# Kernel optimization log

Hardware: AMD Instinct MI355X
Metric: run time of the kernel (lower is better)

Reference implementation:

```python
import jax, jax.numpy as jnp
from jax import lax
import numpy as np

D_MODEL = 2048
BATCH = 4
SEQ = 2048
DEPTH = 2

GRID_W = 64
CTX_LEN = 256
HEAD_DIM = 128
NA_HEADS = 6
MLA_HEADS = 5
RET_HEADS = 5
NA_WIDTH = NA_HEADS * HEAD_DIM
MLA_WIDTH = MLA_HEADS * HEAD_DIM
RET_WIDTH = RET_HEADS * HEAD_DIM
MIX_WIDTH = NA_WIDTH + MLA_WIDTH + RET_WIDTH
NA_WIN_R = 8
NA_WIN_C = 16
NA_QB = 16
NA_BAND = 2 * NA_WIN_C
MLA_Q_RANK = 512
MLA_KV_RANK = 512
MLA_NOPE = 128
MLA_ROPE = 64
MLA_V = 128
RET_CHUNK = 128
RET_DK = HEAD_DIM
D_FF = 5632
CONV_W = 3
ROPE_BASE = 10000.0
Q_BLOCK = 128
LN_EPS = 1e-5
RMS_EPS = 1e-6
NEG_INF = -1e30
DEEPNORM_ALPHA = (2 * DEPTH) ** 0.25
DEEPNORM_BETA = (8 * DEPTH) ** -0.25
IN_SPLITS = (NA_WIDTH, NA_WIDTH, NA_WIDTH, MLA_Q_RANK, MLA_KV_RANK, MLA_ROPE, RET_WIDTH, RET_WIDTH, RET_WIDTH, RET_WIDTH)
IN_WIDTH = sum(IN_SPLITS)


def layer_norm(x, g, b):
    xf = x.astype(jnp.float32)
    mu = xf.mean(-1, keepdims=True)
    var = jnp.square(xf - mu).mean(-1, keepdims=True)
    return ((xf - mu) * lax.rsqrt(var + LN_EPS) * g + b).astype(x.dtype)


def rms_norm(x, g):
    xf = x.astype(jnp.float32)
    return (xf * lax.rsqrt(jnp.square(xf).mean(-1, keepdims=True) + RMS_EPS) * g).astype(x.dtype)


def head_norm(x):
    xf = x.astype(jnp.float32)
    mu = xf.mean(-1, keepdims=True)
    var = jnp.square(xf - mu).mean(-1, keepdims=True)
    return ((xf - mu) * lax.rsqrt(var + LN_EPS)).astype(x.dtype)


def modulate(x, shift, scale):
    return x * (1.0 + scale) + shift


def split_heads(a, h):
    return a.reshape(a.shape[:-1] + (h, a.shape[-1] // h))


def split_cols(p):
    return jnp.split(p, [int(i) for i in np.cumsum(IN_SPLITS)[:-1]], axis=-1)


def axial_rope_tables(T, rot_dim):
    t = jnp.arange(T)
    row = (t // GRID_W).astype(jnp.float32)
    col = (t % GRID_W).astype(jnp.float32)
    nf = rot_dim // 4
    inv = ROPE_BASE ** (-jnp.arange(nf, dtype=jnp.float32) / nf)
    ar = row[:, None] * inv[None]
    ac = col[:, None] * inv[None]
    ang = jnp.concatenate([ar, ar, ac, ac], -1)
    return jnp.cos(ang), jnp.sin(ang)


def apply_rope(x, cos, sin):
    shape = (x.shape[1],) + (1,) * (x.ndim - 3) + (x.shape[-1],)
    cos = cos.reshape(shape)
    sin = sin.reshape(shape)
    half = x.shape[-1] // 2
    nf = half // 2

    def rot_half(y):
        return jnp.concatenate([-y[..., nf:], y[..., :nf]], -1)

    x_rot = jnp.concatenate([rot_half(x[..., :half]), rot_half(x[..., half:])], -1)
    return (x * cos + x_rot * sin).astype(x.dtype)


def dense_attention(q, k, v):
    B, Tq, H, dk = q.shape
    nb = Tq // Q_BLOCK
    scale = dk ** -0.5
    qb = q.reshape(B, nb, Q_BLOCK, H, dk).transpose(1, 0, 2, 3, 4)

    def block(q_blk):
        s = jnp.einsum('bqhd,bkhd->bhqk', q_blk, k).astype(jnp.float32) * scale
        p = jax.nn.softmax(s, axis=-1).astype(v.dtype)
        return jnp.einsum('bhqk,bkhd->bqhd', p, v)

    out = lax.map(block, qb)
    return out.transpose(1, 0, 2, 3, 4).reshape(B, Tq, H, v.shape[-1])


def neighborhood_attention(q, k, v, kc, vc, rpb):
    B, T, H, d = q.shape
    rows = T // GRID_W
    kr = min(NA_WIN_R, rows)
    ncb = GRID_W // NA_QB
    scale = d ** -0.5
    q_col = np.arange(GRID_W).reshape(ncb, NA_QB)
    col_start = np.clip(q_col - NA_WIN_C // 2, 0, GRID_W - NA_WIN_C)
    band_start = np.minimum(col_start[:, 0], GRID_W - NA_BAND)
    key_col = band_start[:, None] + np.arange(NA_BAND)[None]
    in_win = (key_col[:, None, :] >= col_start[..., None]) & (key_col[:, None, :] < col_start[..., None] + NA_WIN_C)
    dc_idx = np.clip(key_col[:, None, :] - q_col[..., None] + NA_WIN_C - 1, 0, 2 * NA_WIN_C - 2)
    mask = in_win[:, :, None, :]
    kg = k.reshape(B, rows, GRID_W, H, d)
    vg = v.reshape(B, rows, GRID_W, H, d)
    qg = q.reshape(B, rows, ncb, NA_QB, H, d).transpose(1, 0, 2, 3, 4, 5)
    n_loc = kr * NA_BAND

    def row_block(args):
        r, q_r = args
        r0 = jnp.clip(r - kr // 2, 0, rows - kr)
        k_r = lax.dynamic_slice_in_dim(kg, r0, kr, axis=1)[:, :, key_col]
        v_r = lax.dynamic_slice_in_dim(vg, r0, kr, axis=1)[:, :, key_col]
        dr_idx = r0 + jnp.arange(kr) - r + NA_WIN_R - 1
        bias = rpb[:, dr_idx[None, None, :, None], dc_idx[:, :, None, :]]
        s_loc = jnp.einsum('bjqhd,bkjchd->bhjqkc', q_r, k_r).astype(jnp.float32) * scale + bias.astype(jnp.float32)
        s_loc = jnp.where(mask, s_loc, NEG_INF)
        s_ctx = jnp.einsum('bjqhd,bnhd->bhjqn', q_r, kc).astype(jnp.float32) * scale
        s = jnp.concatenate([s_loc.reshape(B, H, ncb, NA_QB, n_loc), s_ctx], -1)
        p = jax.nn.softmax(s, axis=-1).astype(v.dtype)
        p_loc = p[..., :n_loc].reshape(B, H, ncb, NA_QB, kr, NA_BAND)
        out = jnp.einsum('bhjqkc,bkjchd->bjqhd', p_loc, v_r) + jnp.einsum('bhjqn,bnhd->bjqhd', p[..., n_loc:], vc)
        return out.reshape(B, GRID_W, H, d)

    out = lax.map(row_block, (jnp.arange(rows), qg))
    return out.transpose(1, 0, 2, 3, 4).reshape(B, T, H, d)


def mla_q(cq, g_q, w_uq, rope):
    q = split_heads(rms_norm(cq, g_q) @ w_uq, MLA_HEADS)
    q_nope, q_pe = q[..., :MLA_NOPE], q[..., MLA_NOPE:]
    if rope is not None:
        q_pe = apply_rope(q_pe, *rope)
    return jnp.concatenate([q_nope, q_pe], -1)


def mla_kv(ckv, kpe, g_kv, w_ukv, rope):
    kv = split_heads(rms_norm(ckv, g_kv) @ w_ukv, MLA_HEADS)
    k_nope, v = kv[..., :MLA_NOPE], kv[..., MLA_NOPE:]
    if rope is not None:
        kpe = apply_rope(kpe, *rope)
    kpe = jnp.broadcast_to(kpe[:, :, None, :], k_nope.shape[:-1] + (MLA_ROPE,))
    return jnp.concatenate([k_nope, kpe], -1), v


def retention_chunked(q, k, v, log_gamma, s0):
    B, T, H, _ = q.shape
    dv = v.shape[-1]
    L = RET_CHUNK
    n = T // L

    def chunks(a):
        return a.astype(jnp.float32).reshape(B, n, L, H, a.shape[-1]).transpose(1, 0, 3, 2, 4)

    pos = jnp.arange(L, dtype=jnp.float32)
    diff = pos[:, None] - pos[None, :]
    decay = jnp.where(diff >= 0, jnp.exp(jnp.maximum(diff, 0.0)[None] * log_gamma[:, None, None]), 0.0)
    q_dec = jnp.exp((pos + 1.0)[None] * log_gamma[:, None])[:, :, None]
    k_dec = jnp.exp((L - 1.0 - pos)[None] * log_gamma[:, None])[:, :, None]
    chunk_dec = jnp.exp(L * log_gamma)[:, None, None]

    def step(state, qkv):
        qi, ki, vi = qkv
        inner = jnp.einsum('bhlm,bhme->bhle', jnp.einsum('bhld,bhmd->bhlm', qi, ki) * decay, vi)
        cross = jnp.einsum('bhld,bhde->bhle', qi * q_dec, state)
        state = chunk_dec * state + jnp.einsum('bhld,bhle->bhde', ki * k_dec, vi)
        return state, inner + cross

    _, out = lax.scan(step, s0.astype(jnp.float32), (chunks(q), chunks(k), chunks(v)))
    return out.transpose(1, 0, 3, 2, 4).reshape(B, T, H, dv).astype(v.dtype)


def retention_final_state(k, v, log_gamma, reverse):
    C = k.shape[1]
    pos = jnp.arange(C, dtype=jnp.float32)
    steps = pos if reverse else (C - 1.0 - pos)
    w = jnp.exp(steps[None, :] * log_gamma[:, None])
    return jnp.einsum('bmhd,bmhe,hm->bhde', k.astype(jnp.float32), v.astype(jnp.float32), w)


def bidir_retention(q, k, v, lg_f, lg_b, s_f, s_b):
    flip = lambda a: jnp.flip(a, axis=1)
    o_f = retention_chunked(q, k, v, lg_f, s_f)
    o_b = flip(retention_chunked(flip(q), flip(k), flip(v), lg_b, s_b))
    return o_f + o_b


def conv_glu(h, w_up, conv_w, conv_b, w_down):
    T = h.shape[1]
    a, u = jnp.split(h @ w_up, 2, axis=-1)
    pad = CONV_W // 2
    ap = jnp.pad(a, ((0, 0), (pad, pad), (0, 0)))
    acc = conv_b
    for i in range(CONV_W):
        acc = acc + ap[:, i:i + T] * conv_w[i]
    return (jax.nn.silu(acc) * u) @ w_down


def setup_inputs(seed: int = 0) -> dict:
    key = jax.random.key(seed)
    ks = jax.random.split(key, 24)
    f32 = jnp.float32
    D = D_MODEL

    def normal(k, shape, scale):
        return jax.random.normal(k, shape, f32) * scale

    return {
        "x": normal(ks[0], (BATCH, SEQ, D), 1.0),
        "c": normal(ks[1], (BATCH, D), 1.0),
        "ctx": normal(ks[2], (BATCH, CTX_LEN, D), 1.0),
        "c_ctx": normal(ks[3], (D,), 1.0),
        "w_ada": normal(ks[4], (DEPTH, D, 6 * D), 0.5 * D ** -0.5),
        "b_ada": normal(ks[5], (DEPTH, 6 * D), 0.02),
        "w_in": normal(ks[6], (DEPTH, D, IN_WIDTH), D ** -0.5),
        "mla_q_norm": 1.0 + normal(ks[7], (DEPTH, MLA_Q_RANK), 0.02),
        "mla_kv_norm": 1.0 + normal(ks[8], (DEPTH, MLA_KV_RANK), 0.02),
        "w_uq": normal(ks[9], (DEPTH, MLA_Q_RANK, MLA_HEADS * (MLA_NOPE + MLA_ROPE)), MLA_Q_RANK ** -0.5),
        "w_ukv": normal(ks[10], (DEPTH, MLA_KV_RANK, MLA_HEADS * (MLA_NOPE + MLA_V)), MLA_KV_RANK ** -0.5),
        "na_rpb": normal(ks[11], (DEPTH, NA_HEADS, 2 * NA_WIN_R - 1, 2 * NA_WIN_C - 1), 0.02),
        "ret_decay": -5.0 - jnp.arange(RET_HEADS, dtype=f32) + normal(ks[12], (DEPTH, 2, RET_HEADS), 0.1),
        "w_o": normal(ks[13], (DEPTH, MIX_WIDTH, D), DEEPNORM_BETA * MIX_WIDTH ** -0.5),
        "ln1_g": 1.0 + normal(ks[14], (DEPTH, D), 0.02),
        "ln1_b": normal(ks[15], (DEPTH, D), 0.02),
        "w_up": normal(ks[16], (DEPTH, D, 2 * D_FF), D ** -0.5),
        "conv_w": normal(ks[17], (DEPTH, CONV_W, D_FF), CONV_W ** -0.5),
        "conv_b": normal(ks[18], (DEPTH, D_FF), 0.02),
        "w_down": normal(ks[19], (DEPTH, D_FF, D), DEEPNORM_BETA * D_FF ** -0.5),
        "ln2_g": 1.0 + normal(ks[20], (DEPTH, D), 0.02),
        "ln2_b": normal(ks[21], (DEPTH, D), 0.02),
    }


def reference(x, c, ctx, c_ctx, w_ada, b_ada, w_in, mla_q_norm, mla_kv_norm, w_uq, w_ukv, na_rpb, ret_decay,
              w_o, ln1_g, ln1_b, w_up, conv_w, conv_b, w_down, ln2_g, ln2_b):
    B, T, _ = x.shape
    rope_pe = axial_rope_tables(T, MLA_ROPE)
    rope_ret = axial_rope_tables(T, RET_DK)
    silu_c = jax.nn.silu(c)
    silu_cc = jax.nn.silu(c_ctx)
    ret_scale = RET_DK ** -0.5
# ... rest of the reference not shown
```

## Files before the change

### kernel.hip

```cpp
#include <hip/hip_runtime.h>
#include <hip/hip_cooperative_groups.h>
#include <cstdio>
namespace cg = cooperative_groups;

#define LAS __attribute__((address_space(3)))
#define DI __device__ __forceinline__
typedef unsigned short bf16_t;
typedef short bf16x8 __attribute__((ext_vector_type(8)));
typedef float f32x4 __attribute__((ext_vector_type(4)));
typedef float f32x2 __attribute__((ext_vector_type(2)));
typedef unsigned u32x2 __attribute__((ext_vector_type(2)));
typedef unsigned u32x4 __attribute__((ext_vector_type(4)));

constexpr int DM = 2048, TL = 2048, CL = 256, RB = 2304, MR = 9216;
constexpr int INW = 5952, INP = 6144, DFF = 5632;
constexpr int C_NAQ = 0, C_NAK = 768, C_NAV = 1536, C_CQ = 2304, C_CKV = 2816, C_KPE = 3328, C_RQ = 3392, C_RK = 4032, C_RV = 4672, C_RG = 5312;
constexpr float ALPHA = 1.4142135623730951f;

constexpr size_t al(size_t x) { return (x + 255) & ~(size_t)255; }
constexpr size_t WS_CTL = 0;
constexpr size_t CTL_BYTES = 32768;
constexpr size_t WS_QCTR = 16384;
constexpr size_t WS_MOD = CTL_BYTES;
constexpr size_t WS_TABM = al(WS_MOD + 2ull * 5 * 12288 * 4);
// ... 59 lines not shown
DI XcdBarrier xcd_barrier_post(unsigned* bar, volatile LAS unsigned* st) {
    XcdBarrier b; b.bar = bar; b.x = xb_xcc_id(); b.st = st;
    if (threadIdx.x == 0) (void)xb_add(&bar[XB_XCNT(b.x)], 1u);
    return b;
}
DI void xcd_barrier_complete(unsigned* bar, unsigned x, unsigned& nloc, unsigned& nx) {
    const unsigned G = gridDim.x;
    unsigned sum, cnt, mine, sp = 0u;
    for (;;) {
        sum = 0u; cnt = 0u; mine = 0u;
#pragma unroll
        for (unsigned j = 0; j < 16; ++j) { const unsigned c = xb_ld(&bar[XB_XCNT(j)]); sum += c; cnt += (c > 0u) ? 1u : 0u; mine = (j == x) ? c : mine; }
        if (sum == G) break;
        __builtin_amdgcn_s_sleep(1);
        if ((++sp & 255u) == 0u) { if (xb_ld(&bar[XB_TMO])) break; if (sp > XB_SPIN_CAP) { atomicAdd(&bar[XB_TMO], 1u); break; } }
    }
    nloc = mine > 0u ? mine : 1u; nx = cnt > 0u ? cnt : 1u;
}
DI void xcd_barrier(const XcdBarrier& b) {
    asm volatile("s_waitcnt vmcnt(0)" ::: "memory");
    __syncthreads();
    if (threadIdx.x == 0) {
        unsigned* bar = b.bar;
        __builtin_amdgcn_s_waitcnt(0);
        unsigned nloc = b.st[0], nx = b.st[1];
        if (nloc == 0u) { xcd_barrier_complete(bar, b.x, nloc, nx); b.st[0] = nloc; b.st[1] = nx; }
        const unsigned old = xb_add(&bar[XB_XSUB(b.x)], 1u);
        const unsigned gen = old / nloc;
        if (old + 1u == (gen + 1u) * nloc) {
            __builtin_amdgcn_fence(__ATOMIC_RELEASE, "agent");
            asm volatile("s_waitcnt vmcnt(0)" ::: "memory");
            const unsigned og = xb_add(&bar[XB_TOP], 1u);
            const unsigned tg = og / nx;
            if (og + 1u == (tg + 1u) * nx) xb_add(&bar[XB_TOPGEN], 1u);
            else XB_SPIN(xb_ld(&bar[XB_TOPGEN]) == tg, bar);
            __builtin_amdgcn_fence(__ATOMIC_ACQUIRE, "agent");
            xb_add(&bar[XB_XGEN(b.x)], 1u);
            asm volatile("s_waitcnt vmcnt(0)" ::: "memory");
        } else {
            XB_SPIN(xb_ld(&bar[XB_XGEN(b.x)]) == gen, bar);
            __builtin_amdgcn_fence(__ATOMIC_ACQUIRE, "agent");
            asm volatile("s_waitcnt vmcnt(0)" ::: "memory");
        }
    }
    __syncthreads();
}
DI int next_item(unsigned* ctr, volatile LAS int* slot) {
    __syncthreads();
    if (threadIdx.x == 0) *slot = (int)xb_add(ctr, 1u);
    __syncthreads();
    return *slot;
}

constexpr int BM = 256, BK = 64, HALF = 128, HTB = HALF * BK * 2, NXCD = 8, WGM = 8;
DI int lds_byte(int r, int c) { const int st = (r >> 4) * 2 + (c >> 5), rr = r & 15, cc = c & 31, ob = rr * 64 + cc * 2; return st * 1024 + (ob ^ (((ob >> 9) & 1) << 5)); }
DI void stage_rc(int b, int& R, int& C) { const int st = b / 1024, sb = b % 1024, swz = sb ^ (((sb >> 9) & 1) << 5); R = (st >> 1) * 16 + swz / 64; C = (st & 1) * 32 + (swz % 64) / 2; }

struct Unit { int pm, pn, kq; };
struct Sched {
    int nM, nN, nwg, G, c, skip_ctx, split;
    DI void init(int nM_, int nN_, int skip, int split_ = 0) { nM = nM_; nN = nN_; nwg = nM * nN; G = gridDim.x; c = blockIdx.x; skip_ctx = skip; split = split_; }
    DI bool next(int i, Unit& u) const {
        const long L = (long)i * G + c;
        u.kq = -1;
        if (split && L >= nwg) {
            const int q = (int)(L - nwg); if (q >= 128) return false;
            const int cu = q >> 2; u.kq = q & 3; u.pm = (cu >> 3) * 9; u.pn = cu & 7; return true;
        }
        if (L >= nwg) return false;
        int wgid = (int)L; { const int q = nwg / NXCD, r = nwg % NXCD, xcd = wgid % NXCD, off = wgid / NXCD; wgid = (xcd < r ? xcd * (q + 1) : r * (q + 1) + (xcd - r) * q) + off; }
        const int nig = WGM * nN, gid = wgid / nig, fm = gid * WGM, gsz = (nM - fm) < WGM ? (nM - fm) : WGM;
        int pm = fm + ((wgid % nig) % gsz); u.pn = (wgid % nig) / gsz;
        if (skip_ctx) pm = (pm >> 3) * 9 + 1 + (pm & 7);
        u.pm = pm; return true;
    }
};

template <class Epi, bool PERMROWS = false>
DI void gemm_phase(LAS unsigned char* lds, const bf16_t* A, int lda, const bf16_t* Bt, int K, const Sched& S, const Epi& E) {
    int tid = threadIdx.x; asm volatile("" : "+v"(tid));
    const int wid = __builtin_amdgcn_readfirstlane(tid >> 6), lane = tid & 63, wr = wid >> 2, wc = wid & 3, fr = lane & 15, fq = lane >> 4;
    const int ntF = K / BK, ntQ = K / (4 * BK); const size_t qstep = (size_t)(K / 4) * 2;
    unsigned voffA[2], voffB[2];
#pragma unroll
    for (int i = 0; i < 2; ++i) { int R, C; stage_rc(tid * 16 + i * 8192, R, C); const int Ra = PERMROWS ? (((R >> 6) * 16 + (R & 15)) * 8 + ((R >> 4) & 3)) : R;
        voffA[i] = (unsigned)(Ra * lda + C) * 2u; voffB[i] = (unsigned)(R * K + C) * 2u; }
    const size_t kstep = (size_t)(BK * 2);
    const size_t hstepA = (size_t)(PERMROWS ? 4 : HALF) * lda * 2, hstepB = (size_t)HALF * K * 2;
    const size_t tstepA = (size_t)BM * lda * 2, tstepB = 2 * hstepB;
    const unsigned ldsw = (unsigned)wid * 1024u;
    const int aoff = lds_byte(wr * 64 + fr, fq * 8), boff = lds_byte(wc * 32 + fr, fq * 8);
#define G_SA(b, h) (((b) * 2 + (h)) * HTB)
#define G_SB(b, h) ((4 + (b) * 2 + (h)) * HTB)
#define G_STAGE(bufoff, gbase, voff) do { _Pragma("unroll") for (int _i = 0; _i < 2; ++_i) \
        __builtin_amdgcn_global_load_lds((const unsigned*)((const char*)(gbase) + (voff)[_i]), (LAS unsigned*)(lds + (bufoff) + ldsw + _i * 8192), 16, 0, 0); } while (0)
#define G_LDA(dst, b, h) do { _Pragma("unroll") for (int m = 0; m < 4; ++m) _Pragma("unroll") for (int k = 0; k < 2; ++k) dst[m][k] = *(const LAS bf16x8*)(lds + G_SA(b, h) + aoff + m * 2048 + k * 1024); } while (0)
#define G_LDB(dst, b, h) do { _Pragma("unroll") for (int n = 0; n < 2; ++n) _Pragma("unroll") for (int k = 0; k < 2; ++k) dst[n][k] = *(const LAS bf16x8*)(lds + G_SB(b, h) + boff + n * 2048 + k * 1024); } while (0)
#define G_MMA(ai, bj, At, Bt_) do { __builtin_amdgcn_s_setprio(1); _Pragma("unroll") for (int m = 0; m < 4; ++m) _Pragma("unroll") for (int n = 0; n < 2; ++n) _Pragma("unroll") for (int k = 0; k < 2; ++k) \
        acc[ai][bj][m][n] = __builtin_amdgcn_mfma_f32_16x16x32_bf16(Bt_[n][k], At[m][k], acc[ai][bj][m][n], 0, 0, 0); __builtin_amdgcn_s_setprio(0); } while (0)
#define G_WAIT_V(n) asm volatile("s_waitcnt vmcnt(" #n ")" ::: "memory")
#define G_WAIT_L(n) asm volatile("s_waitcnt lgkmcnt(" #n ")" ::: "memory")
#define G_BAR __builtin_amdgcn_s_barrier()
#define G_SCHED __builtin_amdgcn_sched_barrier(0)
    Unit cur, nxt; int ui = 0;
    if (!S.next(0, cur)) return;
    f32x4 acc[2][2][4][2];
// ... 19 lines not shown
        for (int t = 0; t < nt; t += 2) {
            const bool last = (t == nt - 2);
            const char* a1 = cA + (size_t)(t + 1) * kstep;
            const char* a2 = last ? nA : cA + (size_t)(t + 2) * kstep; const char* b2 = last ? nB : cB + (size_t)(t + 2) * kstep;
            const char* a3 = a2 + kstep; const char* b3 = b2 + kstep;
            G_LDB(B0, 0, 0); G_SCHED; G_LDA(At, 0, 0); G_STAGE(G_SA(1, 1), a1 + hstepA, voffA);
            G_WAIT_L(8); G_BAR; G_WAIT_L(0); G_MMA(0, 0, At, B0); G_BAR; G_SCHED;
            G_LDB(B1, 0, 1); G_STAGE(G_SB(0, 0), b2, voffB);
            G_BAR; G_WAIT_L(0); G_MMA(0, 1, At, B1); G_BAR;
            G_LDA(At, 0, 1); G_STAGE(G_SA(0, 0), a2, voffA);
            G_BAR; G_WAIT_L(0); G_MMA(1, 0, At, B0); G_BAR; G_SCHED;
            G_STAGE(G_SB(0, 1), b2 + hstepB, voffB);
            G_WAIT_V(6); G_BAR; G_MMA(1, 1, At, B1); G_BAR;
            G_LDB(B0, 1, 0); G_SCHED; G_LDA(At, 1, 0); G_STAGE(G_SA(0, 1), a2 + hstepA, voffA);
            G_WAIT_L(8); G_BAR; G_WAIT_L(0); G_MMA(0, 0, At, B0); G_BAR; G_SCHED;
            G_LDB(B1, 1, 1); G_STAGE(G_SB(1, 0), b3, voffB);
            G_BAR; G_WAIT_L(0); G_MMA(0, 1, At, B1); G_BAR;
            G_LDA(At, 1, 1); G_STAGE(G_SA(1, 0), a3, voffA);
            G_BAR; G_WAIT_L(0); G_MMA(1, 0, At, B0); G_BAR; G_SCHED;
            G_STAGE(G_SB(1, 1), b3 + hstepB, voffB);
            G_WAIT_V(6); G_BAR; G_MMA(1, 1, At, B1); G_BAR;
        }
        E(acc, cur, wr, wc, fr, fq);
        if (!has_next) break;
#pragma unroll
        for (int a = 0; a < 2; ++a)
#pragma unroll
            for (int b = 0; b < 2; ++b)
#pragma unroll
                for (int m = 0; m < 4; ++m)
#pragma unroll
                    for (int n = 0; n < 2; ++n) acc[a][b][m][n] = (f32x4){0.f, 0.f, 0.f, 0.f};
        cur = nxt; cA = nA; cB = nB; ++ui; nt = cur.kq >= 0 ? ntQ : ntF;
    }
    G_WAIT_V(0);
    if (wr == 0) G_BAR;
    G_BAR;
#undef G_SA
#undef G_SB
#undef G_STAGE
#undef G_LDA
#undef G_LDB
#undef G_MMA
}

DI void st_bf16x4(bf16_t* p, f32x4 v) { u32x2 w; w.x = cvt_pk_bf16(v[0], v[1]); w.y = cvt_pk_bf16(v[2], v[3]); *(u32x2*)p = w; }
DI void rope4(f32x4& v0, f32x4& v1, const float* tab  ) {
    const f32x4 t0 = *(const f32x4*)tab, t1 = *(const f32x4*)(tab + 4);
    const float c[4] = {t0[0], t0[2], t1[0], t1[2]}, s[4] = {t0[1], t0[3], t1[1], t1[3]};
#pragma unroll
    for (int j = 0; j < 4; ++j) { const float a = v0[j], b = v1[j]; v0[j] = a * c[j] - b * s[j]; v1[j] = b * c[j] + a * s[j]; }
}

DI void st_tr16x32(LAS unsigned char* area, bf16_t* dst_f0_t0  , f32x4 v0, f32x4 v1, int fr, int fq, int lane) {
    const unsigned p01 = cvt_pk_bf16(v0[0], v0[1]), p23 = cvt_pk_bf16(v0[2], v0[3]), q01 = cvt_pk_bf16(v1[0], v1[1]), q23 = cvt_pk_bf16(v1[2], v1[3]);
    LAS bf16_t* w = (LAS bf16_t*)(area + (4 * fq) * 32 + fr * 2);
    w[0 * 16] = (bf16_t)(p01 & 0xffffu); w[1 * 16] = (bf16_t)(p01 >> 16); w[2 * 16] = (bf16_t)(p23 & 0xffffu); w[3 * 16] = (bf16_t)(p23 >> 16);
    w[16 * 16] = (bf16_t)(q01 & 0xffffu); w[17 * 16] = (bf16_t)(q01 >> 16); w[18 * 16] = (bf16_t)(q23 & 0xffffu); w[19 * 16] = (bf16_t)(q23 >> 16);
    asm volatile("s_waitcnt lgkmcnt(0)" ::: "memory");
    const u32x4 row = *(const LAS u32x4*)(area + (lane >> 1) * 32 + (lane & 1) * 16);
    asm volatile("" ::: "memory");
    *(u32x4*)(dst_f0_t0 + (size_t)(lane >> 1) * RB + (lane & 1) * 8) = row;
}
struct EpiInproj {
    unsigned char* ws; LAS unsigned char* spare;
    DI void operator()(const f32x4 (&acc)[2][2][4][2], const Unit& u, int wr, int wc, int fr, int fq) const {
        bf16_t* P = (bf16_t*)(ws + WS_P);
        const int b = u.pm / 9;
#pragma unroll
        for (int ai = 0; ai < 2; ++ai)
#pragma unroll
            for (int m = 0; m < 4; ++m) {
                const int row = u.pm * BM + ai * HALF + wr * 64 + m * 16 + fr;
                const int r = row - b * RB; const bool lat = r >= CL; const int t = r - CL;
#pragma unroll
                for (int bj = 0; bj < 2; ++bj) {
                    const int colg = u.pn * BM + bj * HALF + wc * 32;
                    f32x4 v0 = acc[ai][bj][m][0], v1 = acc[ai][bj][m][1];
                    const int c0 = colg + 4 * fq;
                    if (colg >= INW) continue;
                    if (colg >= C_NAV && colg < C_CQ) {
                        st_tr16x32(spare + (wr * 4 + wc) * 1024, (bf16_t*)(ws + WS_VTNA) + ((size_t)b * 768 + (colg - C_NAV)) * RB + (r - fr), v0, v1, fr, fq, fq * 16 + fr);
                    } else if (colg >= C_RV && colg < C_RG) {
                        st_tr16x32(spare + (wr * 4 + wc) * 1024, (bf16_t*)(ws + WS_VTR) + ((size_t)b * 640 + (colg - C_RV)) * RB + (r - fr), v0, v1, fr, fq, fq * 16 + fr);
                    } else if (colg >= C_KPE && colg < C_RQ) {
                        if (lat) rope4(v0, v1, (const float*)(ws + WS_TABM) + ((size_t)t * 32 + ((colg - C_KPE) >> 5) * 16 + 4 * fq) * 2);
                        bf16_t* kp = (bf16_t*)(ws + WS_KPE) + (size_t)row * 64 + (c0 - C_KPE);
                        st_bf16x4(kp, v0); st_bf16x4(kp + 16, v1);
                    } else if (colg >= C_RQ && colg < C_RV) {
                        if (lat) rope4(v0, v1, (const float*)(ws + WS_TABR) + ((size_t)t * 64 + (((colg - C_RQ) & 127) >> 5) * 16 + 4 * fq) * 2);
                        if (colg >= C_RK) {
                            v0 *= 0.08838834764831845f; v1 *= 0.08838834764831845f;
                            st_tr16x32(spare + (wr * 4 + wc) * 1024, (bf16_t*)(ws + WS_KTR) + ((size_t)b * 640 + (colg - C_RK)) * RB + (r - fr), v0, v1, fr, fq, fq * 16 + fr);
                        }
                        st_bf16x4(P + (size_t)row * INP + c0, v0); st_bf16x4(P + (size_t)row * INP + c0 + 16, v1);
                    } else {
                        if (colg >= C_CQ && colg < C_KPE) {
                            float ss = v0[0] * v0[0] + v0[1] * v0[1] + v0[2] * v0[2] + v0[3] * v0[3] + v1[0] * v1[0] + v1[1] * v1[1] + v1[2] * v1[2] + v1[3] * v1[3];
                            ss += __shfl_xor(ss, 16); ss += __shfl_xor(ss, 32);
                            if (fq == 0) ((float*)(ws + WS_SSQ))[(size_t)row * 32 + ((colg - C_CQ) >> 5)] = ss;
                        }
                        st_bf16x4(P + (size_t)row * INP + c0, v0); st_bf16x4(P + (size_t)row * INP + c0 + 16, v1);
                    }
                }
            }
    }
};

DI float row_rstd(const unsigned char* ws, int row, int which, int fq) {
    const f32x4 s4 = *(const f32x4*)((const float*)(ws + WS_SSQ) + (size_t)row * 32 + which * 16 + fq * 4);
    float ss = s4[0] + s4[1] + s4[2] + s4[3];
    ss += __shfl_xor(ss, 16); ss += __shfl_xor(ss, 32);
    return rsqrtf(ss * (1.f / 512.f) + 1e-6f);
}

struct EpiQup {
    unsigned char* ws;
    DI void operator()(const f32x4 (&acc)[2][2][4][2], const Unit& u, int wr, int wc, int fr, int fq) const {
        bf16_t* Q = (bf16_t*)(ws + WS_QM);
        const int b = u.pm / 9;
#pragma unroll
        for (int ai = 0; ai < 2; ++ai)
#pragma unroll
            for (int m = 0; m < 4; ++m) {
                const int row = u.pm * BM + ai * HALF + wr * 64 + m * 16 + fr;
                const int r = row - b * RB; const bool lat = r >= CL; const int t = r - CL;
                const float rs = row_rstd(ws, row, 0, fq);
#pragma unroll
                for (int bj = 0; bj < 2; ++bj) {
                    const int colg = u.pn * BM + bj * HALF + wc * 32;
                    if (colg >= 960) continue;
                    f32x4 v0 = acc[ai][bj][m][0] * rs, v1 = acc[ai][bj][m][1] * rs;
                    const int hc = colg % 192;
                    if (hc >= 128 && lat) rope4(v0, v1, (const float*)(ws + WS_TABM) + ((size_t)t * 32 + ((hc - 128) >> 5) * 16 + 4 * fq) * 2);
                    st_bf16x4(Q + (size_t)row * 960 + colg + 4 * fq, v0); st_bf16x4(Q + (size_t)row * 960 + colg + 4 * fq + 16, v1);
                }
            }
    }
};

struct EpiKVup {
    unsigned char* ws;
    DI void operator()(const f32x4 (&acc)[2][2][4][2], const Unit& u, int wr, int wc, int fr, int fq) const {
        bf16_t* Km = (bf16_t*)(ws + WS_KM);
        const int b = u.pm / 9, head = u.pn;
#pragma unroll
// ... 478 lines not shown
        __syncthreads();
    }
#pragma unroll
    for (int qg = 0; qg < 2; ++qg) {
        float l = lsum[qg]; l += __shfl_xor(l, 16); l += __shfl_xor(l, 32);
        const float inv = 1.f / l;
        bf16_t* op = Ob + (size_t)(wid * 32 + qg * 16 + r16) * DM + q4 * 4;
#pragma unroll
        for (int d = 0; d < 8; ++d) st_bf16x4(op + d * 16, oacc[qg][d] * inv);
    }
#undef DA_LOAD
#undef DA_STORE
}

DI void phase_dense_attn(const Params& p, int l, LAS unsigned char* lds) {
    unsigned char* ws = p.ws;
    const bf16_t* P = (const bf16_t*)(ws + WS_P); bf16_t* ymix = (bf16_t*)(ws + WS_YMIX);
    const int n_lat = 4 * 5 * 8, n_ctx = (l == 0) ? (20 + 24) : 0;
    for (int it = blockIdx.x; it < n_lat + n_ctx; it += gridDim.x) {
        if (it < n_lat) {
            const int qb = it & 7, h = (it >> 3) % 5, b = it / 40; const size_t rowb = (size_t)b * RB, row0 = rowb + CL + qb * 256;
            dense_attn_item<192>(lds, (const bf16_t*)(ws + WS_QM) + row0 * 960 + h * 192, 960, (const bf16_t*)(ws + WS_KM) + rowb * 640 + h * 128, 640, (const bf16_t*)(ws + WS_KPE) + rowb * 64,
                                 (const bf16_t*)(ws + WS_VTM) + ((size_t)b * 640 + h * 128) * RB, RB, 0.07216878364870322f * 1.4426950408889634f, ymix + row0 * DM + 768 + h * 128);
        } else if (it < n_lat + 20) {
            const int i2 = it - n_lat, h = i2 % 5, b = i2 / 5; const size_t rowb = (size_t)b * RB;
            dense_attn_item<192>(lds, (const bf16_t*)(ws + WS_QM) + rowb * 960 + h * 192, 960, (const bf16_t*)(ws + WS_KM) + rowb * 640 + h * 128, 640, (const bf16_t*)(ws + WS_KPE) + rowb * 64,
                                 (const bf16_t*)(ws + WS_VTM) + ((size_t)b * 640 + h * 128) * RB, CL, 0.07216878364870322f * 1.4426950408889634f, ymix + rowb * DM + 768 + h * 128);
        } else {
            const int i2 = it - n_lat - 20, h = i2 % 6, b = i2 / 6; const size_t rowb = (size_t)b * RB;
            dense_attn_item<128>(lds, P + rowb * INP + C_NAQ + h * 128, INP, P + rowb * INP + C_NAK + h * 128, INP, nullptr,
                                 (const bf16_t*)(ws + WS_VTNA) + ((size_t)b * 768 + h * 128) * RB, CL, 0.08838834764831845f * 1.4426950408889634f, ymix + rowb * DM + h * 128);
        }
    }
}

DI bf16x8 scale_bf16x8(bf16x8 v, const float* w) {
    u32x4 o;
    o.x = cvt_pk_bf16(bf2f((bf16_t)v[0]) * w[0], bf2f((bf16_t)v[1]) * w[1]); o.y = cvt_pk_bf16(bf2f((bf16_t)v[2]) * w[2], bf2f((bf16_t)v[3]) * w[3]);
    o.z = cvt_pk_bf16(bf2f((bf16_t)v[4]) * w[4], bf2f((bf16_t)v[5]) * w[5]); o.w = cvt_pk_bf16(bf2f((bf16_t)v[6]) * w[6], bf2f((bf16_t)v[7]) * w[7]);
    return __builtin_bit_cast(bf16x8, o);
}
DI bf16x8 scale1_bf16x8(bf16x8 v, float w) {
    u32x4 o;
    o.x = cvt_pk_bf16(bf2f((bf16_t)v[0]) * w, bf2f((bf16_t)v[1]) * w); o.y = cvt_pk_bf16(bf2f((bf16_t)v[2]) * w, bf2f((bf16_t)v[3]) * w);
    o.z = cvt_pk_bf16(bf2f((bf16_t)v[4]) * w, bf2f((bf16_t)v[5]) * w); o.w = cvt_pk_bf16(bf2f((bf16_t)v[6]) * w, bf2f((bf16_t)v[7]) * w);
    return __builtin_bit_cast(bf16x8, o);
}
DI float ret_lg2(const Params& p, int l, int dir, int h) { return log1pf(-exp2f(p.in[12][(l * 2 + dir) * 5 + h])) * 1.4426950408889634f; }

DI void phase_ret_scan(const Params& p, int l, LAS unsigned char* lds) {
    const int tid = otid(), lane = tid & 63, wid = tid >> 6, r16 = lane & 15, q4 = lane >> 4;
    unsigned char* ws = p.ws;
    volatile LAS int* slot = (volatile LAS int*)(lds + LDS_CTRL + 64);
    unsigned* ctr = (unsigned*)(ws + WS_QCTR + 256 * (3 + l));
    constexpr int VRS = RB * 2 + 16;
    for (;;) {
        const int it = next_item(ctr, slot);
        if (it >= 320) break;
        const int dvb = it & 7, dir = (it >> 3) & 1, h = (it >> 4) % 5, b = it / 80, dkb = wid;
        {
            const bf16_t* vsrc = (const bf16_t*)(ws + WS_VTR) + ((size_t)b * 640 + h * 128 + dvb * 16) * RB;
            u32x4 t[9];
#pragma unroll
            for (int i = 0; i < 9; ++i) { const int cid = tid + i * 512, rr = cid / 288, cc = cid % 288; t[i] = *(const u32x4*)(vsrc + (size_t)rr * RB + cc * 8); }
#pragma unroll
            for (int i = 0; i < 9; ++i) { const int cid = tid + i * 512, rr = cid / 288, cc = cid % 288; *(LAS u32x4*)(lds + rr * VRS + cc * 16) = t[i]; }
        }
        const float lg = ret_lg2(p, l, dir, h), gL = exp2f(lg * 128.f);
        float wt[4][8];
#pragma unroll
        for (int ks = 0; ks < 4; ++ks)
#pragma unroll
            for (int e = 0; e < 8; ++e) { const int pp = ks * 32 + q4 * 8 + e; wt[ks][e] = exp2f(lg * (float)(dir == 0 ? 127 - pp : pp)); }
        const bf16_t* kt = (const bf16_t*)(ws + WS_KTR) + ((size_t)b * 640 + h * 128 + dkb * 16 + r16) * RB + q4 * 8;
        const LAS unsigned char* vl = lds + r16 * VRS + q4 * 16;
        bf16_t* sb = (bf16_t*)(ws + WS_S) + ((size_t)((b * 5 + h) * 2 + dir) * 18) * 16384 + (dvb * 16 + r16) * 128 + dkb * 16 + q4 * 4;
        f32x4 st = (f32x4){0.f, 0.f, 0.f, 0.f};
        bf16x8 ca[4];
        { const int c0 = dir == 0 ? 0 : 1;
#pragma unroll
          for (int ks = 0; ks < 4; ++ks) ca[ks] = *(const bf16x8*)(kt + c0 * 128 + ks * 32); }
        __syncthreads();
#pragma unroll 2
        for (int step = 0; step < 18; ++step) {
            const int c = dir == 0 ? step : (step < 2 ? 1 - step : 19 - step);
            const int sn = step < 17 ? step + 1 : 17;
            const int cn = dir == 0 ? sn : (sn < 2 ? 1 - sn : 19 - sn);
            bf16x8 na_[4];
#pragma unroll
            for (int ks = 0; ks < 4; ++ks) na_[ks] = *(const bf16x8*)(kt + cn * 128 + ks * 32);
            st_bf16x4(sb + (size_t)c * 16384, st);
            f32x4 u = (f32x4){0.f, 0.f, 0.f, 0.f};
#pragma unroll
            for (int ks = 0; ks < 4; ++ks) u = MFMA16(scale_bf16x8(ca[ks], wt[ks]), *(const LAS bf16x8*)(vl + (c * 128 + ks * 32) * 2), u);
            st = st * gL + u;
#pragma unroll
            for (int ks = 0; ks < 4; ++ks) ca[ks] = na_[ks];
        }
    }
}

DI void ret_out_item(const Params& p, int l, int b, int h, int c, LAS unsigned char* lds) {
    const int tid = otid(), lane = tid & 63, wid = tid >> 6, r16 = lane & 15, q4 = lane >> 4;
    unsigned char* ws = p.ws;
    const bf16_t* P = (const bf16_t*)(ws + WS_P);
    const float lgf = ret_lg2(p, l, 0, h), lgb = ret_lg2(p, l, 1, h);
    const size_t rowb = (size_t)b * RB; const int tok0 = c * 128, tl = wid * 16 + r16;
    const size_t row = rowb + tok0 + tl;
    constexpr int RS = 272, MB = 128 * RS;
    {
        const bf16_t* Sf = (const bf16_t*)(ws + WS_S) + ((size_t)((b * 5 + h) * 2 + 0) * 18 + c) * 16384;
        const bf16_t* Sb = (const bf16_t*)(ws + WS_S) + ((size_t)((b * 5 + h) * 2 + 1) * 18 + c) * 16384;
        const bf16_t* Kc = P + (rowb + tok0) * INP + C_RK + h * 128;
        const bf16_t* Vc = (const bf16_t*)(ws + WS_VTR) + ((size_t)b * 640 + h * 128) * RB + tok0;
        u32x4 t0[4], t1[4], t2[4], t3[4];
#pragma unroll
        for (int i = 0; i < 4; ++i) {
            const int cid = tid + i * 512, rr = cid >> 4, cc = cid & 15;
            t0[i] = *(const u32x4*)(Sf + rr * 128 + cc * 8); t1[i] = *(const u32x4*)(Sb + rr * 128 + cc * 8);
            t2[i] = *(const u32x4*)(Kc + (size_t)rr * INP + cc * 8); t3[i] = *(const u32x4*)(Vc + (size_t)rr * RB + cc * 8);
        }
#pragma unroll
        for (int i = 0; i < 4; ++i) {
            const int cid = tid + i * 512, rr = cid >> 4, cc = cid & 15;
            *(LAS u32x4*)(lds + 0 * MB + rr * RS + cc * 16) = t0[i]; *(LAS u32x4*)(lds + 1 * MB + rr * RS + cc * 16) = t1[i];
            *(LAS u32x4*)(lds + 2 * MB + rr * RS + cc * 16) = t2[i]; *(LAS u32x4*)(lds + 3 * MB + rr * RS + cc * 16) = t3[i];
        }
    }
    bf16x8 qf[4], qff[4], qfb[4];
    const float qdf = exp2f(lgf * (float)(tl + 1)), qdb = exp2f(lgb * (float)(128 - tl));
#pragma unroll
    for (int ks = 0; ks < 4; ++ks) { qf[ks] = *(const bf16x8*)(P + row * INP + C_RQ + h * 128 + ks * 32 + q4 * 8); qff[ks] = scale1_bf16x8(qf[ks], qdf); qfb[ks] = scale1_bf16x8(qf[ks], qdb); }
    f32x4 oacc[8];
#pragma unroll
    for (int d = 0; d < 8; ++d) oacc[d] = (f32x4){0.f, 0.f, 0.f, 0.f};
    __syncthreads();
    const LAS unsigned char* sfp = lds + 0 * MB + r16 * RS + q4 * 16;
    const LAS unsigned char* sbp = lds + 1 * MB + r16 * RS + q4 * 16;
    const LAS unsigned char* kcp = lds + 2 * MB + r16 * RS + q4 * 16;
    const LAS unsigned char* vtp = lds + 3 * MB + r16 * RS + q4 * 8;
#pragma unroll
    for (int d = 0; d < 8; ++d)
#pragma unroll
        for (int ks = 0; ks < 4; ++ks) {
            oacc[d] = MFMA16(*(const LAS bf16x8*)(sfp + d * 16 * RS + ks * 64), qff[ks], oacc[d]);
            oacc[d] = MFMA16(*(const LAS bf16x8*)(sbp + d * 16 * RS + ks * 64), qfb[ks], oacc[d]);
        }
#pragma unroll
    for (int kc = 0; kc < 4; ++kc) {
        f32x4 s[2];
#pragma unroll
// ... 215 lines not shown
            }
            __builtin_amdgcn_s_setprio(0);
        }
        const int nb_ = (t + 1) % 3;
        if (t & 1) { if (t + 1 < ntl) NA_STORE(nb_, kstA, vstA); if (t + 3 < ntl) NA_LOAD(t + 3, kstA, vstA); }
        else       { if (t + 1 < ntl) NA_STORE(nb_, kstB, vstB); if (t + 3 < ntl) NA_LOAD(t + 3, kstB, vstB); }
        __syncthreads();
    }
#undef NA_TB
#undef NA_LOAD
#undef NA_STORE
    float lt = lsum; lt += __shfl_xor(lt, 16); lt += __shfl_xor(lt, 32);
    const float inv = 1.f / lt;
    bf16_t* op = (bf16_t*)(ws + WS_YMIX) + rowq * DM + h * 128 + q4 * 4;
#pragma unroll
    for (int d = 0; d < 8; ++d) st_bf16x4(op + d * 16, oacc[d] * inv);
}

DI void dense192_item(unsigned char* ws, LAS unsigned char* lds, int b, int h, int q0, int nk) {
    const size_t rowb = (size_t)b * RB, row0 = rowb + q0;
    dense_attn_item<192>(lds, (const bf16_t*)(ws + WS_QM) + row0 * 960 + h * 192, 960, (const bf16_t*)(ws + WS_KM) + rowb * 640 + h * 128, 640, (const bf16_t*)(ws + WS_KPE) + rowb * 64,
                         (const bf16_t*)(ws + WS_VTM) + ((size_t)b * 640 + h * 128) * RB, nk, 0.07216878364870322f * 1.4426950408889634f, (bf16_t*)(ws + WS_YMIX) + row0 * DM + 768 + h * 128);
}
DI void phase_mixers(const Params& p, int l, LAS unsigned char* lds) {
    unsigned char* ws = p.ws;
    volatile LAS int* slot = (volatile LAS int*)(lds + LDS_CTRL + 64);
    unsigned* ctr = (unsigned*)(ws + WS_QCTR + 256 * (1 + l));
    const int nc = (l == 0) ? 18 : 16, n_ro = 20 * nc, n_na = 384, n_ctx = (l == 0) ? 44 : 0;
    const int e0 = 160, e1 = e0 + n_ro, e2 = e1 + n_na, e3 = e2 + n_ctx;
    int it = next_item(ctr, slot);
    while (it < e0) { dense192_item(ws, lds, it / 40, (it >> 3) % 5, CL + (it & 7) * 256, RB); it = next_item(ctr, slot); }
    while (it < e1) { const int i2 = it - e0, c = (i2 % nc) + (18 - nc), bh = i2 / nc; ret_out_item(p, l, bh / 5, bh % 5, c, lds); it = next_item(ctr, slot); }
    while (it < e2) { const int i2 = it - e1; na_block_item(p, l, i2 / 96, (i2 >> 4) % 6, i2 & 15, lds); it = next_item(ctr, slot); }
    if (l == 0) {
        while (it < e2 + 20) { const int i2 = it - e2; dense192_item(ws, lds, i2 / 5, i2 % 5, 0, CL); it = next_item(ctr, slot); }
        while (it < e3) {
            const int i2 = it - e2 - 20, h = i2 % 6, b = i2 / 6; const size_t rowb = (size_t)b * RB;
            const bf16_t* P = (const bf16_t*)(ws + WS_P);
            dense_attn_item<128>(lds, P + rowb * INP + C_NAQ + h * 128, INP, P + rowb * INP + C_NAK + h * 128, INP, nullptr,
                                 (const bf16_t*)(ws + WS_VTNA) + ((size_t)b * 768 + h * 128) * RB, CL, 0.08838834764831845f * 1.4426950408889634f, (bf16_t*)(ws + WS_YMIX) + rowb * DM + h * 128);
            it = next_item(ctr, slot);
        }
    }
}

#define IN(k) (true)
#define SEAM(k) do { if ((k) != 19) xcd_barrier(bar); } while (0)
template <int L>
DI void layer_body(const Params& p, LAS unsigned char* lds, cg::grid_group& grid, const XcdBarrier& bar) {
        constexpr int l = L; constexpr int pb = 2 + 9 * l; constexpr bool last = (l == 1);
        unsigned char* ws = p.ws; asm volatile("" : "+s"(ws));
        const float* mod = (const float*)(ws + WS_MOD);
        if (IN(pb + 0)) {
            Sched S; S.init(36, 24, 0); EpiInproj E{ws, lds + 131072};
            gemm_phase(lds, (const bf16_t*)(ws + WS_H), DM, (const bf16_t*)(ws + WS_WIN) + (size_t)l * 6144 * 2048, 2048, S, E);
            SEAM(pb + 0);
        }
        if (IN(pb + 1)) {
            { Sched S; S.init(36, 4, 0); EpiQup E{ws}; gemm_phase(lds, (const bf16_t*)(ws + WS_P) + C_CQ, INP, (const bf16_t*)(ws + WS_WUQ) + (size_t)l * 1024 * 512, 512, S, E); }
            { Sched S; S.init(36, 5, 0); EpiKVup E{ws}; gemm_phase(lds, (const bf16_t*)(ws + WS_P) + C_CKV, INP, (const bf16_t*)(ws + WS_WUKV) + (size_t)l * 1280 * 512, 512, S, E); }
            phase_ret_scan(p, l, lds);
            SEAM(pb + 1);
        }
        if (IN(pb + 2)) { phase_mixers(p, l, lds); SEAM(pb + 2); }
        if (IN(pb + 3)) {
            Sched S; S.init(32, 8, 1, last ? 0 : 1); EpiResid E{ws, mod + (size_t)(l * 5) * 12288 + 2 * 2048, l == 0 ? nullptr : p.in[20], l == 0 ? nullptr : p.in[21]};
            gemm_phase(lds, (const bf16_t*)(ws + WS_YMIX), DM, (const bf16_t*)(ws + WS_WO) + (size_t)l * 2048 * 2048, 2048, S, E);
            SEAM(pb + 3);
        }
        if (IN(pb + 4)) { phase_ln(p, p.in[14] + l * DM, p.in[15] + l * DM, mod + (size_t)(l * 5) * 12288 + 3 * 2048, last, false, last ? nullptr : mod + (size_t)(l * 5 + 4) * 12288 + 2 * 2048, nullptr, nullptr); SEAM(pb + 4); }
        if (IN(pb + 5)) {
            Sched S; S.init(last ? 32 : 36, 44, last); EpiUpGlu E{ws, p.in[17] + (size_t)l * 3 * DFF, p.in[18] + (size_t)l * DFF};
            gemm_phase<EpiUpGlu, true>(lds, (const bf16_t*)(ws + WS_H), DM, (const bf16_t*)(ws + WS_WUP) + (size_t)l * 11264 * 2048, 2048, S, E);
            SEAM(pb + 5);
        }
        if (IN(pb + 7)) {
            Sched S; S.init(32, 8, 1, last ? 0 : 1); EpiResid E{ws, mod + (size_t)(l * 5) * 12288 + 5 * 2048, p.in[14] + l * DM, p.in[15] + l * DM};
            { Unit u0; for (int i = 0; i < 2; ++i) if (S.next(i, u0)) glu_fix_panel(p, l, u0.pm);
              asm volatile("s_waitcnt vmcnt(0)" ::: "memory"); __syncthreads(); }
            gemm_phase(lds, (const bf16_t*)(ws + WS_G), DFF, (const bf16_t*)(ws + WS_WDN) + (size_t)l * 2048 * 5632, 5632, S, E);
            SEAM(pb + 7);
        }
        if (IN(pb + 8)) { phase_ln(p, p.in[20] + l * DM, p.in[21] + l * DM, mod + (size_t)((last ? 0 : l + 1) * 5) * 12288, last, last, last ? nullptr : mod + (size_t)(l * 5 + 4) * 12288 + 5 * 2048, p.in[14] + l * DM, p.in[15] + l * DM); SEAM(pb + 8); }
    }

__global__ void __launch_bounds__(512, 2) fwd_kernel(Params p) {
    extern __shared__ __attribute__((aligned(16))) unsigned char smem[];
    LAS unsigned char* lds = (LAS unsigned char*)smem;
    cg::grid_group grid = cg::this_grid();
    if (threadIdx.x < 32) ((volatile LAS unsigned*)(lds + LDS_CTRL))[threadIdx.x] = 0u;
    __syncthreads();
    const XcdBarrier bar = xcd_barrier_post((unsigned*)(p.ws + WS_CTL), (volatile LAS unsigned*)(lds + LDS_CTRL));
    if (p.ph_lo == 0x7fffffff) grid.sync();
    if (IN(0)) { phase_prep(p, lds); xcd_barrier(bar); }
    if (IN(1)) { phase_init_x(p); SEAM(1); }
    layer_body<0>(p, lds, grid, bar);
    layer_body<1>(p, lds, grid, bar);
}

extern "C" void kernel_launch(void* const* d_in, const int* in_sizes, int n_in, void* d_out, int out_size, void* d_ws, size_t ws_size, hipStream_t stream) {
    static int grid = 0;
    if (grid == 0) {
        if (n_in != 22 || ws_size < WS_END) { fprintf(stderr, "kernel_launch: need 22 inputs and %zu bytes of workspace (got %d, %zu)\n", (size_t)WS_END, n_in, ws_size); grid = -1; return; }
        int dev = 0, cus = 0, per_cu = 0;
        hipGetDevice(&dev); hipDeviceGetAttribute(&cus, hipDeviceAttributeMultiprocessorCount, dev);
        if (hipFuncSetAttribute((const void*)fwd_kernel, hipFuncAttributeMaxDynamicSharedMemorySize, LDS_BYTES) != hipSuccess) { fprintf(stderr, "kernel_launch: hipFuncSetAttribute failed\n"); grid = -1; return; }
        hipOccupancyMaxActiveBlocksPerMultiprocessor(&per_cu, (const void*)fwd_kernel, 512, LDS_BYTES);
// ... 14 lines not shown
```

Baseline: 2.674 ms.

## Replace LDS-staged transposed stores with direct scatter and XCD-local retention scan queues

Result: no change. 2.642 ms (-1.2%).

```diff
diff --git a/kernel.hip b/kernel.hip
--- a/kernel.hip
+++ b/kernel.hip
@@ -135,6 +135,19 @@
     return *slot;
 }
 
+DI int next_item_xcd(unsigned* ctr0  , int xcc0, int per_q, volatile LAS int* slot) {
+    __syncthreads();
+    if (threadIdx.x == 0) {
+        int res = -1;
+        for (int qi = 0; qi < 8 && res < 0; ++qi) {
+            const int xq = (xcc0 + qi) & 7; unsigned* c = ctr0 + 64 * xq;
+            if (xb_ld(c) < (unsigned)per_q) { const int li = (int)xb_add(c, 1u); if (li < per_q) res = xq * per_q + li; }
+        }
+        *slot = res;
+    }
+    __syncthreads();
+    return *slot;
+}
 constexpr int BM = 256, BK = 64, HALF = 128, HTB = HALF * BK * 2, NXCD = 8, WGM = 8;
 DI int lds_byte(int r, int c) { const int st = (r >> 4) * 2 + (c >> 5), rr = r & 15, cc = c & 31, ob = rr * 64 + cc * 2; return st * 1024 + (ob ^ (((ob >> 9) & 1) << 5)); }
 DI void stage_rc(int b, int& R, int& C) { const int st = b / 1024, sb = b % 1024, swz = sb ^ (((sb >> 9) & 1) << 5); R = (st >> 1) * 16 + swz / 64; C = (st & 1) * 32 + (swz % 64) / 2; }
@@ -260,18 +273,8 @@
     for (int j = 0; j < 4; ++j) { const float a = v0[j], b = v1[j]; v0[j] = a * c[j] - b * s[j]; v1[j] = b * c[j] + a * s[j]; }
 }
 
-DI void st_tr16x32(LAS unsigned char* area, bf16_t* dst_f0_t0  , f32x4 v0, f32x4 v1, int fr, int fq, int lane) {
-    const unsigned p01 = cvt_pk_bf16(v0[0], v0[1]), p23 = cvt_pk_bf16(v0[2], v0[3]), q01 = cvt_pk_bf16(v1[0], v1[1]), q23 = cvt_pk_bf16(v1[2], v1[3]);
-    LAS bf16_t* w = (LAS bf16_t*)(area + (4 * fq) * 32 + fr * 2);
-    w[0 * 16] = (bf16_t)(p01 & 0xffffu); w[1 * 16] = (bf16_t)(p01 >> 16); w[2 * 16] = (bf16_t)(p23 & 0xffffu); w[3 * 16] = (bf16_t)(p23 >> 16);
-    w[16 * 16] = (bf16_t)(q01 & 0xffffu); w[17 * 16] = (bf16_t)(q01 >> 16); w[18 * 16] = (bf16_t)(q23 & 0xffffu); w[19 * 16] = (bf16_t)(q23 >> 16);
-    asm volatile("s_waitcnt lgkmcnt(0)" ::: "memory");
-    const u32x4 row = *(const LAS u32x4*)(area + (lane >> 1) * 32 + (lane & 1) * 16);
-    asm volatile("" ::: "memory");
-    *(u32x4*)(dst_f0_t0 + (size_t)(lane >> 1) * RB + (lane & 1) * 8) = row;
-}
 struct EpiInproj {
-    unsigned char* ws; LAS unsigned char* spare;
+    unsigned char* ws;
     DI void operator()(const f32x4 (&acc)[2][2][4][2], const Unit& u, int wr, int wc, int fr, int fq) const {
         bf16_t* P = (bf16_t*)(ws + WS_P);
         const int b = u.pm / 9;
@@ -288,9 +291,13 @@
                     const int c0 = colg + 4 * fq;
                     if (colg >= INW) continue;
                     if (colg >= C_NAV && colg < C_CQ) {
-                        st_tr16x32(spare + (wr * 4 + wc) * 1024, (bf16_t*)(ws + WS_VTNA) + ((size_t)b * 768 + (colg - C_NAV)) * RB + (r - fr), v0, v1, fr, fq, fq * 16 + fr);
+                        bf16_t* vt = (bf16_t*)(ws + WS_VTNA) + ((size_t)b * 768 + (c0 - C_NAV)) * RB + r;
+#pragma unroll
+                        for (int j = 0; j < 4; ++j) { vt[(size_t)j * RB] = f2bf(v0[j]); vt[(size_t)(16 + j) * RB] = f2bf(v1[j]); }
                     } else if (colg >= C_RV && colg < C_RG) {
-                        st_tr16x32(spare + (wr * 4 + wc) * 1024, (bf16_t*)(ws + WS_VTR) + ((size_t)b * 640 + (colg - C_RV)) * RB + (r - fr), v0, v1, fr, fq, fq * 16 + fr);
+                        bf16_t* vt = (bf16_t*)(ws + WS_VTR) + ((size_t)b * 640 + (c0 - C_RV)) * RB + r;
+#pragma unroll
+                        for (int j = 0; j < 4; ++j) { vt[(size_t)j * RB] = f2bf(v0[j]); vt[(size_t)(16 + j) * RB] = f2bf(v1[j]); }
                     } else if (colg >= C_KPE && colg < C_RQ) {
                         if (lat) rope4(v0, v1, (const float*)(ws + WS_TABM) + ((size_t)t * 32 + ((colg - C_KPE) >> 5) * 16 + 4 * fq) * 2);
                         bf16_t* kp = (bf16_t*)(ws + WS_KPE) + (size_t)row * 64 + (c0 - C_KPE);
@@ -299,7 +306,9 @@
                         if (lat) rope4(v0, v1, (const float*)(ws + WS_TABR) + ((size_t)t * 64 + (((colg - C_RQ) & 127) >> 5) * 16 + 4 * fq) * 2);
                         if (colg >= C_RK) {
                             v0 *= 0.08838834764831845f; v1 *= 0.08838834764831845f;
-                            st_tr16x32(spare + (wr * 4 + wc) * 1024, (bf16_t*)(ws + WS_KTR) + ((size_t)b * 640 + (colg - C_RK)) * RB + (r - fr), v0, v1, fr, fq, fq * 16 + fr);
+                            bf16_t* kt = (bf16_t*)(ws + WS_KTR) + ((size_t)b * 640 + (c0 - C_RK)) * RB + r;
+#pragma unroll
+                            for (int j = 0; j < 4; ++j) { kt[(size_t)j * RB] = f2bf(v0[j]); kt[(size_t)(16 + j) * RB] = f2bf(v1[j]); }
                         }
                         st_bf16x4(P + (size_t)row * INP + c0, v0); st_bf16x4(P + (size_t)row * INP + c0 + 16, v1);
                     } else {
@@ -884,11 +893,13 @@
     const int tid = otid(), lane = tid & 63, wid = tid >> 6, r16 = lane & 15, q4 = lane >> 4;
     unsigned char* ws = p.ws;
     volatile LAS int* slot = (volatile LAS int*)(lds + LDS_CTRL + 64);
-    unsigned* ctr = (unsigned*)(ws + WS_QCTR + 256 * (3 + l));
     constexpr int VRS = RB * 2 + 16;
-    for (;;) {
-        const int it = next_item(ctr, slot);
-        if (it >= 320) break;
+    const int xcc0 = (int)(xb_xcc_id() & 7u);
+    unsigned* ctr0 = (unsigned*)(ws + WS_QCTR + 256 * (8 + 8 * l));
+    {
+      for (;;) {
+        const int it = next_item_xcd(ctr0, xcc0, 40, slot);
+        if (it < 0) break;
         const int dvb = it & 7, dir = (it >> 3) & 1, h = (it >> 4) % 5, b = it / 80, dkb = wid;
         {
             const bf16_t* vsrc = (const bf16_t*)(ws + WS_VTR) + ((size_t)b * 640 + h * 128 + dvb * 16) * RB;
@@ -929,6 +940,7 @@
 #pragma unroll
             for (int ks = 0; ks < 4; ++ks) ca[ks] = na_[ks];
         }
+      }
     }
 }
 
@@ -1250,7 +1262,7 @@
         unsigned char* ws = p.ws; asm volatile("" : "+s"(ws));
         const float* mod = (const float*)(ws + WS_MOD);
         if (IN(pb + 0)) {
-            Sched S; S.init(36, 24, 0); EpiInproj E{ws, lds + 131072};
+            Sched S; S.init(36, 24, 0); EpiInproj E{ws};
             gemm_phase(lds, (const bf16_t*)(ws + WS_H), DM, (const bf16_t*)(ws + WS_WIN) + (size_t)l * 6144 * 2048, 2048, S, E);
             SEAM(pb + 0);
         }
```
